# Kernel tuning notes

Hardware: AMD Instinct MI355X
Metric: run time of the kernel (lower is better)

Reference implementation:

```python
"""Hybrid bidirectional encoder trunk: DEPTH layers of a Hymba-style parallel-head-group block.

Each layer:
  h = RMSNorm(x)
  z = h @ w_in                       (one combined projection, columns partitioned among head groups)
  A: windowed GQA (+-128 tokens, banded 128-blocks) with QK-norm, partial rotary, per-head sink logit
  B: chunked gMLP spatial gating   u * (W_s LN(v) + b) over chunks of 128 positions, one W_s per head
  C: Conformer conv module         GLU -> depthwise conv (31, centred) -> LayerNorm -> swish
  x = x + w_out( concat_g RMSNorm_g(out_g) )   (w_out rows also act as the conv module's final pointwise proj)
  x = x + SwiGLU(RMSNorm(x))
  x = x + (p[i] @ w_ple_proj) * sigmoid(RMSNorm(x) @ w_ple_gate)

Inputs: x (BATCH, SEQ, D_MODEL) f32, p (DEPTH, BATCH, SEQ, 256) f32, positions (BATCH, SEQ) int32,
plus per-layer parameters stacked on a leading DEPTH axis.
Output: (BATCH, SEQ, D_MODEL).
"""
import math
import jax, jax.numpy as jnp
from jax import lax

D_MODEL = 1024
BATCH = 8
SEQ = 4096
DEPTH = 2

HEAD_DIM = 64
D_MIX = D_MODEL
ATTN_WIDTH = D_MIX // 2
ATTN_Q_HEADS = ATTN_WIDTH // HEAD_DIM
ATTN_KV_HEADS = ATTN_Q_HEADS // 4
ATTN_GROUP = ATTN_Q_HEADS // ATTN_KV_HEADS
KV_WIDTH = ATTN_KV_HEADS * HEAD_DIM
WINDOW = 128
BLOCK = 128
ROPE_THETA = 500000.0
ROT_DIM = HEAD_DIM // 4
GM_WIDTH = D_MIX // 4
GM_HEADS = GM_WIDTH // HEAD_DIM
CHUNK = 128
CONV_CH = D_MIX - ATTN_WIDTH - GM_WIDTH
CONV_WIDTH = 31
CONV_PAD = CONV_WIDTH // 2
D_FF = ((8 * D_MODEL // 3 + 255) // 256) * 256
PLE_DIM = 256
EPS = 1e-6
NEG_INF = -1e30

Q_OFF = 0
K_OFF = Q_OFF + ATTN_WIDTH
V_OFF = K_OFF + KV_WIDTH
GM_OFF = V_OFF + KV_WIDTH
CONV_OFF = GM_OFF + 2 * GM_WIDTH
IN_COLS = CONV_OFF + 2 * CONV_CH


def rms_norm(x, g):
    xf = x.astype(jnp.float32)
    y = xf * lax.rsqrt(jnp.mean(xf * xf, axis=-1, keepdims=True) + EPS)
    return (y * g.astype(jnp.float32)).astype(x.dtype)


def layer_norm(x, g, b):
    xf = x.astype(jnp.float32)
    mu = jnp.mean(xf, axis=-1, keepdims=True)
    xc = xf - mu
    y = xc * lax.rsqrt(jnp.mean(xc * xc, axis=-1, keepdims=True) + EPS)
    return (y * g.astype(jnp.float32) + b.astype(jnp.float32)).astype(x.dtype)


def rope_tables(positions):
    inv_freq = ROPE_THETA ** (-jnp.arange(0, ROT_DIM, 2, dtype=jnp.float32) / ROT_DIM)
    ang = positions.astype(jnp.float32)[..., None] * inv_freq
    return jnp.cos(ang)[:, :, None, :], jnp.sin(ang)[:, :, None, :]


def apply_partial_rope(x, cos, sin):
    xr = x[..., :ROT_DIM].astype(jnp.float32)
    half = ROT_DIM // 2
    x1, x2 = xr[..., :half], xr[..., half:]
    rot = jnp.concatenate([x1 * cos - x2 * sin, x2 * cos + x1 * sin], axis=-1)
    return jnp.concatenate([rot.astype(x.dtype), x[..., ROT_DIM:]], axis=-1)


def band_mask(n_blocks, seq):
    qi = jnp.arange(BLOCK)[:, None]
    kj = jnp.arange(3 * BLOCK)[None, :]
    rel = kj - BLOCK - qi
    in_band = jnp.abs(rel) <= WINDOW
    key_abs = jnp.arange(n_blocks)[:, None, None] * BLOCK - BLOCK + kj[None]
    in_range = (key_abs >= 0) & (key_abs < seq)
    return in_band[None] & in_range


def windowed_gqa_with_sink(q, k, v, sink):
    B, S = q.shape[0], q.shape[1]
    nb = S // BLOCK
    qb = q.reshape(B, nb, BLOCK, ATTN_KV_HEADS, ATTN_GROUP, HEAD_DIM)
    pad = ((0, 0), (BLOCK, BLOCK), (0, 0), (0, 0))
    kp = jnp.pad(k, pad).reshape(B, nb + 2, BLOCK, ATTN_KV_HEADS, HEAD_DIM)
    vp = jnp.pad(v, pad).reshape(B, nb + 2, BLOCK, ATTN_KV_HEADS, HEAD_DIM)
    kw = jnp.concatenate([kp[:, :-2], kp[:, 1:-1], kp[:, 2:]], axis=2)
    vw = jnp.concatenate([vp[:, :-2], vp[:, 1:-1], vp[:, 2:]], axis=2)
    s = jnp.einsum('bnqhgd,bnkhd->bnhgqk', qb, kw,
                   preferred_element_type=jnp.float32) * (1.0 / math.sqrt(HEAD_DIM))
    mask = band_mask(nb, S)[None, :, None, None]
    s = jnp.where(mask, s, NEG_INF)
    sink_l = sink.astype(jnp.float32).reshape(ATTN_KV_HEADS, ATTN_GROUP)[None, None, :, :, None, None]
    m = jnp.maximum(jnp.max(s, axis=-1, keepdims=True), sink_l)
    e = jnp.exp(s - m)
    denom = jnp.sum(e, axis=-1, keepdims=True) + jnp.exp(sink_l - m)
    pr = (e / denom).astype(v.dtype)
    o = jnp.einsum('bnhgqk,bnkhd->bnqhgd', pr, vw)
    return o.reshape(B, S, ATTN_WIDTH)


def spatial_gating(uv, ln_g, ln_b, ws, bs):
    B, S = uv.shape[0], uv.shape[1]
    u, v = uv[..., :GM_WIDTH], uv[..., GM_WIDTH:]
    v = layer_norm(v, ln_g, ln_b)
    vb = v.reshape(B, S // CHUNK, CHUNK, GM_HEADS, HEAD_DIM)
    sg = jnp.einsum('hpq,bnqhd->bnphd', ws, vb) + bs.T[None, None, :, :, None]
    return u * sg.reshape(B, S, GM_WIDTH)


def conformer_conv(ag, conv_w, conv_b, ln_g, ln_b):
    a, g = ag[..., :CONV_CH], ag[..., CONV_CH:]
    glu = a * jax.nn.sigmoid(g)
    y = lax.conv_general_dilated(glu, conv_w[:, None, :], window_strides=(1,),
                                 padding=[(CONV_PAD, CONV_PAD)],
                                 dimension_numbers=('NWC', 'WIO', 'NWC'),
                                 feature_group_count=CONV_CH) + conv_b
    y = layer_norm(y, ln_g, ln_b)
    return jax.nn.silu(y)


def setup_inputs(seed: int = 0) -> dict:
    key = jax.random.key(seed)
    ks = jax.random.split(key, 24)
    f32 = jnp.float32

    def nrm(k, shape, scale):
        return jax.random.normal(k, shape, f32) * scale

    def gain(k, shape):
        return 1.0 + 0.02 * jax.random.normal(k, shape, f32)

    x = jax.random.normal(ks[0], (BATCH, SEQ, D_MODEL), f32)
    p = jax.random.normal(ks[1], (DEPTH, BATCH, SEQ, PLE_DIM), f32)
    positions = jnp.broadcast_to(jnp.arange(SEQ, dtype=jnp.int32), (BATCH, SEQ))
    return {
        "x": x,
        "p": p,
        "positions": positions,
        "norm_mix_g": gain(ks[2], (DEPTH, D_MODEL)),
        "w_in": nrm(ks[3], (DEPTH, D_MODEL, IN_COLS), D_MODEL ** -0.5),
        "q_norm_g": gain(ks[4], (DEPTH, HEAD_DIM)),
        "k_norm_g": gain(ks[5], (DEPTH, HEAD_DIM)),
        "sink": nrm(ks[6], (DEPTH, ATTN_Q_HEADS), 0.5),
        "gm_ln_g": gain(ks[7], (DEPTH, GM_WIDTH)),
        "gm_ln_b": nrm(ks[8], (DEPTH, GM_WIDTH), 0.02),
        "gm_ws": nrm(ks[9], (DEPTH, GM_HEADS, CHUNK, CHUNK), CHUNK ** -0.5),
        "gm_bs": gain(ks[10], (DEPTH, GM_HEADS, CHUNK)),
        "conv_w": nrm(ks[11], (DEPTH, CONV_WIDTH, CONV_CH), CONV_WIDTH ** -0.5),
        "conv_b": nrm(ks[12], (DEPTH, CONV_CH), 0.02),
        "conv_ln_g": gain(ks[13], (DEPTH, CONV_CH)),
        "conv_ln_b": nrm(ks[14], (DEPTH, CONV_CH), 0.02),
        "out_norm_g": gain(ks[15], (DEPTH, D_MIX)),
        "w_out": nrm(ks[16], (DEPTH, D_MIX, D_MODEL), D_MIX ** -0.5),
        "norm_ffn_g": gain(ks[17], (DEPTH, D_MODEL)),
        "w_gate_up": nrm(ks[18], (DEPTH, D_MODEL, 2 * D_FF), D_MODEL ** -0.5),
        "w_down": nrm(ks[19], (DEPTH, D_FF, D_MODEL), D_FF ** -0.5),
        "ple_norm_g": gain(ks[20], (DEPTH, D_MODEL)),
        "w_ple_gate": nrm(ks[21], (DEPTH, D_MODEL, D_MODEL), D_MODEL ** -0.5),
        "w_ple_proj": nrm(ks[22], (DEPTH, PLE_DIM, D_MODEL), PLE_DIM ** -0.5),
    }


def reference(x, p, positions, norm_mix_g, w_in, q_norm_g, k_norm_g, sink,
              gm_ln_g, gm_ln_b, gm_ws, gm_bs, conv_w, conv_b, conv_ln_g, conv_ln_b,
              out_norm_g, w_out, norm_ffn_g, w_gate_up, w_down,
              ple_norm_g, w_ple_gate, w_ple_proj):
    B, S = x.shape[0], x.shape[1]
    cos, sin = rope_tables(positions)
    for i in range(DEPTH):
        h = rms_norm(x, norm_mix_g[i])
        z = h @ w_in[i]

        q = z[..., Q_OFF:K_OFF].reshape(B, S, ATTN_Q_HEADS, HEAD_DIM)
        k = z[..., K_OFF:V_OFF].reshape(B, S, ATTN_KV_HEADS, HEAD_DIM)
        v = z[..., V_OFF:GM_OFF].reshape(B, S, ATTN_KV_HEADS, HEAD_DIM)
        q = apply_partial_rope(rms_norm(q, q_norm_g[i]), cos, sin)
        k = apply_partial_rope(rms_norm(k, k_norm_g[i]), cos, sin)
        o_attn = windowed_gqa_with_sink(q, k, v, sink[i])

        uv = jax.nn.gelu(z[..., GM_OFF:CONV_OFF], approximate=False)
        o_gm = spatial_gating(uv, gm_ln_g[i], gm_ln_b[i], gm_ws[i], gm_bs[i])

        o_conv = conformer_conv(z[..., CONV_OFF:IN_COLS], conv_w[i], conv_b[i],
                                conv_ln_g[i], conv_ln_b[i])

        g_out = out_norm_g[i]
        merged = jnp.concatenate([
            rms_norm(o_attn, g_out[:ATTN_WIDTH]),
            rms_norm(o_gm, g_out[ATTN_WIDTH:ATTN_WIDTH + GM_WIDTH]),
            rms_norm(o_conv, g_out[ATTN_WIDTH + GM_WIDTH:]),
        ], axis=-1)
        x = x + merged @ w_out[i]

        hf = rms_norm(x, norm_ffn_g[i]) @ w_gate_up[i]
        x = x + (jax.nn.silu(hf[..., :D_FF]) * hf[..., D_FF:]) @ w_down[i]

        gate = jax.nn.sigmoid(rms_norm(x, ple_norm_g[i]) @ w_ple_gate[i])
        x = x + (p[i] @ w_ple_proj[i]) * gate
    return x
```

## Files before the change

kernel.hip:

```cpp
#include <hip/hip_runtime.h>
#include <cstdio>
#include <cstdint>
#include <type_traits>

#ifndef REP_GU
#define REP_GU 1
#endif
#ifndef REP_IP
#define REP_IP 1
#endif
#ifndef REP_MIX
#define REP_MIX 1
#endif
#ifndef REPEAT_STEP
#define REPEAT_STEP -1
#endif
#ifndef ATT_STAGGER
#define ATT_STAGGER 40
#endif
#ifndef MK_N_LAUNCHES
#define MK_N_LAUNCHES 1
#endif

constexpr int D_MODEL = 1024, BATCH = 8, SEQ = 4096, DEPTH = 2, M = BATCH * SEQ;
// ... 14 lines not shown
constexpr size_t MiB = 1u << 20;
constexpr size_t WS_CTL = 0, CTL_ZERO_BYTES = 1 * MiB;
constexpr size_t WS_COS = 1 * MiB, WS_SIN = 2 * MiB;
constexpr size_t WS_PARTA = 3 * MiB, WS_PARTB = 5 * MiB;
constexpr size_t WS_VSTAT = 7 * MiB;
constexpr size_t WS_ARSTD = 7 * MiB;
constexpr size_t WS_WSBF = 7 * MiB + 512 * 1024;
constexpr size_t WS_W = 8 * MiB, W_LAYER = 24 * MiB + 512 * 1024;
constexpr size_t WO_IN = 0, WO_OUT = 3 * MiB + 512 * 1024, WO_GU = 5 * MiB + 512 * 1024, WO_DOWN = 16 * MiB + 512 * 1024, WO_PG = 22 * MiB, WO_PP = 24 * MiB;
static_assert(WS_W + 2 * W_LAYER <= 64 * MiB, "weight copies end below xbf");
constexpr size_t WS_XBF = 64 * MiB;
constexpr size_t WS_PJ = 128 * MiB;
constexpr size_t WS_PBF = 192 * MiB;
constexpr size_t WS_R1 = 224 * MiB;
constexpr size_t WS_Q = WS_R1, WS_K = WS_R1 + 32 * MiB, WS_V = WS_R1 + 40 * MiB, WS_U = WS_R1 + 48 * MiB, WS_VV = WS_R1 + 64 * MiB, WS_GLU = WS_R1 + 80 * MiB;
constexpr size_t WS_MERGED = WS_R1 + 96 * MiB;
constexpr size_t WS_XBF2 = 400 * MiB;
constexpr size_t WS_ACT = WS_R1;
constexpr size_t WS_X8 = 464 * MiB;
constexpr size_t WS_END = 496 * MiB;

typedef unsigned short bf16;
typedef float f32x4 __attribute__((ext_vector_type(4)));
typedef unsigned u32x4 __attribute__((ext_vector_type(4)));
typedef unsigned u32x2 __attribute__((ext_vector_type(2)));
#define LAS __attribute__((address_space(3)))
#define GAS __attribute__((address_space(1)))
typedef GAS unsigned gu32;
#define RLX_AGENT __ATOMIC_RELAXED, __HIP_MEMORY_SCOPE_AGENT

__device__ __forceinline__ unsigned f2bf(float f) { unsigned u = __builtin_bit_cast(unsigned, f); return (u + 0x7fffu + ((u >> 16) & 1u)) >> 16; }
// ... 66 lines not shown
        unsigned* bar = b.bar;
        __builtin_amdgcn_s_waitcnt(0);
        unsigned nloc = b.st[0], nx = b.st[1];
        if (nloc == 0u) { xcd_barrier_complete(bar, b.x, nloc, nx); b.st[0] = nloc; b.st[1] = nx; }
        const unsigned old = xb_add(&bar[XB_XSUB(b.x)], 1u);
        const unsigned gen = old / nloc;
        if (old + 1u == (gen + 1u) * nloc) {
            __builtin_amdgcn_fence(__ATOMIC_RELEASE, "agent");
            asm volatile("s_waitcnt vmcnt(0)" ::: "memory");
            (void)xb_add(&bar[XB_TOP], 1u);
        }
        XB_SPIN(xb_ld(&bar[XB_TOP]) < (gen + 1u) * nx, bar);
        __builtin_amdgcn_fence(__ATOMIC_ACQUIRE, "agent");
        asm volatile("s_waitcnt vmcnt(0)" ::: "memory");
    }
    __syncthreads();
}

namespace pg8 {
#define PG8_LAS __attribute__((address_space(3)))
typedef unsigned short bf16_t;
typedef short bf16x8 __attribute__((ext_vector_type(8)));
typedef float f32x4 __attribute__((ext_vector_type(4)));
typedef unsigned u32x4 __attribute__((ext_vector_type(4)));
constexpr int BM = 256, BK = 64, HALF = 128, HTB = HALF * BK * 2  , STAGE_BYTES = 8 * HTB, NXCD = 8, WGM = 8;

__host__ __device__ __forceinline__ int lds_byte(int r, int c) { const int st = (r >> 4) * 2 + (c >> 5), rr = r & 15, cc = c & 31, ob = rr * 64 + cc * 2; return st * 1024 + (ob ^ (((ob >> 9) & 1) << 5)); }
__host__ __device__ __forceinline__ void stage_rc(int b, int& R, int& C) { const int st = b / 1024, sb = b % 1024, swz = sb ^ (((sb >> 9) & 1) << 5); R = (st >> 1) * 16 + swz / 64; C = (st & 1) * 32 + (swz % 64) / 2; }
__host__ __device__ __forceinline__ int perm32(int rho) { const int n = rho >> 4, i = rho & 15; return 8 * (i >> 2) + 4 * n + (i & 3); }

// ... 131 lines not shown
                    *(u32x4*)(O + (size_t)row * 256) = pack8(a0 * sigm4(g0), a1 * sigm4(g1)); }
        }
    }
};
struct EpiStore {
    static constexpr bool PERM = true, AFTER_DRAIN = false;
    bf16_t* O; int ldc;
    __device__ __forceinline__ void operator()(const f32x4 (&acc)[2][2][4][2], const Unit& u, int wr, int wc, int fr, int fq) const {
        asm volatile("" : "+v"(fr), "+v"(fq));
        const int rowb = u.pm * BM + wr * 64 + fr, colb = u.pn * BM + wc * 32 + 8 * fq;
#pragma unroll
        for (int ai = 0; ai < 2; ++ai)
#pragma unroll
            for (int m = 0; m < 4; ++m) { const int row = rowb + ai * HALF + m * 16;
#pragma unroll
                for (int bj = 0; bj < 2; ++bj) *(u32x4*)((unsigned char*)O + tiled_off(row, 2 * (colb + HALF * bj), 2 * ldc)) = pack8(acc[ai][bj][m][0], acc[ai][bj][m][1]); }
    }
};
struct EpiGateUp {
    static constexpr bool PERM = true, AFTER_DRAIN = false;
    RstdTab rt; unsigned char* ACT;
    __device__ __forceinline__ void operator()(const f32x4 (&acc)[2][2][4][2], const Unit& u, int wr, int wc, int fr, int fq) const {
        asm volatile("" : "+v"(fr), "+v"(fq));
        const int rowb = u.pm * BM + wr * 64 + fr;
        float rs[2][4]; epi_rstd(rt, u.pm, wr * 64 + fr, rs);
        const int cb = 128 * u.pn + wc * 32 + 8 * fq; const bool f8t = 128 * u.pn < DOWN_K8;
        const int bc = f8t ? cb : DOWN_K8 + 2 * (cb - DOWN_K8);
#pragma unroll
        for (int ai = 0; ai < 2; ++ai)
#pragma unroll
            for (int m = 0; m < 4; ++m) { const int row = rowb + ai * HALF + m * 16; const float r = rs[ai][m];
// ... 10 lines not shown
    }
};
__device__ __forceinline__ f32x4 unpk_lo(const u32x4 w) { return (f32x4){__builtin_bit_cast(float, w.x << 16), __builtin_bit_cast(float, w.x & 0xffff0000u), __builtin_bit_cast(float, w.y << 16), __builtin_bit_cast(float, w.y & 0xffff0000u)}; }
__device__ __forceinline__ f32x4 unpk_hi(const u32x4 w) { return (f32x4){__builtin_bit_cast(float, w.z << 16), __builtin_bit_cast(float, w.z & 0xffff0000u), __builtin_bit_cast(float, w.w << 16), __builtin_bit_cast(float, w.w & 0xffff0000u)}; }
template <int MODE, bool OF32, bool ROWSC = false, bool X8 = false> struct EpiResid {
    static constexpr bool PERM = true, AFTER_DRAIN = false;
    const bf16_t* xin_bf; float* xout_f; bf16_t* xbf; const bf16_t* pj; RstdTab rt; float* part_out; unsigned char* x8;
    __device__ __forceinline__ void operator()(const f32x4 (&acc)[2][2][4][2], const Unit& u, int wr, int wc, int fr, int fq) const {
        asm volatile("" : "+v"(fr), "+v"(fq));
        const int rowb = u.pm * BM + wr * 64 + fr, colb = u.pn * BM + wc * 32 + 8 * fq;
        float rs[2][4];
        if (MODE == 1 || ROWSC) epi_rstd(rt, u.pm, wr * 64 + fr, rs);
        constexpr int PD = 2, NS = PD + 1;
        u32x4 xs[NS][2], ps[NS][2];
#define EPR_ISSUE(rg) do { const int row_ = rowb + ((rg) >> 2) * HALF + ((rg) & 3) * 16; _Pragma("unroll") for (int bj = 0; bj < 2; ++bj) { const size_t o_ = tiled_off(row_, 2 * (colb + HALF * bj), 2048); \
            xs[(rg) % NS][bj] = *(const u32x4*)((const unsigned char*)xin_bf + o_); if (MODE == 1) ps[(rg) % NS][bj] = *(const u32x4*)((const unsigned char*)pj + o_); } } while (0)
#pragma unroll
        for (int rg = 0; rg < PD; ++rg) EPR_ISSUE(rg);
#pragma unroll
        for (int rg = 0; rg < 8; ++rg) { const int ai = rg >> 2, m = rg & 3;
                if (rg + PD < 8) EPR_ISSUE(rg + PD);
                asm volatile("" ::: "memory");
                const int row = rowb + ai * HALF + m * 16; const size_t off = (size_t)row * 1024 + colb; float ss = 0.f;
#pragma unroll
                for (int bj = 0; bj < 2; ++bj) {
                    const size_t offt = tiled_off(row, 2 * (colb + HALF * bj), 2048);
                    const u32x4 xw = xs[rg % NS][bj];
                    const f32x4 x0 = unpk_lo(xw), x1 = unpk_hi(xw);
                    f32x4 o0, o1;
                    if (MODE == 0) { if (ROWSC || X8) { const float r = ROWSC ? rs[ai][m] : (1.0f / W8_SCALE); o0 = x0 + acc[ai][bj][m][0] * r; o1 = x1 + acc[ai][bj][m][1] * r; } else { o0 = x0 + acc[ai][bj][m][0]; o1 = x1 + acc[ai][bj][m][1]; } }
                    else { const u32x4 pw = ps[rg % NS][bj]; const float r = X8 ? rs[ai][m] * (1.0f / W8_SCALE) : rs[ai][m];
                        o0 = x0 + unpk_lo(pw) * sigm4(acc[ai][bj][m][0] * r); o1 = x1 + unpk_hi(pw) * sigm4(acc[ai][bj][m][1] * r); }
                    if (OF32) { *(f32x4*)(xout_f + off + HALF * bj) = o0; *(f32x4*)(xout_f + off + HALF * bj + 4) = o1; }
                    else *(u32x4*)((unsigned char*)xbf + offt) = pack8(o0, o1);
                    if (X8 && MODE == 0) *(u32x2_*)(x8 + tiled_off(row, colb + HALF * bj, 1024)) = pack8_fp8(o0, o1);
                    ss += dot4(o0) + dot4(o1);
                }
                if (!OF32) { ss = xsum_16_32(ss);
                    if (fq == 0) part_out[(size_t)(4 * u.pn + wc) * M + row] = ss; }
                asm volatile("" ::: "memory"); }
#undef EPR_ISSUE
    }
};
template <class Epi, class Sched, bool ALIGN_EPI = false, bool SP2 = false, int F8M = 0, bool ATILED = false>
__device__ __forceinline__ void gemm_phase(PG8_LAS unsigned char* lds, const Gemm g, const Sched& S, const Epi& E, const int tid_in, const TabJob tj = TabJob{nullptr, 0}, const RstdTab tab = RstdTab{-1, -1, -1, -1, nullptr}) {
    int tid_ = tid_in; asm volatile("" : "+v"(tid_));
    const int tid = tid_, wid = __builtin_amdgcn_readfirstlane(tid >> 6), lane = tid & 63, wr = wid >> 2, wc = wid & 3, fr = lane & 15, fq = lane >> 4;
    const int K = g.K, nt = K / BK;
// ... 136 lines not shown
    double ts = 1.0, tc = 1.0;
#pragma unroll
    for (int k = 14; k >= 1; --k) { ts = 1.0 - ts * r2 * (1.0 / (double)((2 * k) * (2 * k + 1))); tc = 1.0 - tc * r2 * (1.0 / (double)((2 * k - 1) * (2 * k))); }
    s = r * ts; c = tc;
}
__device__ __forceinline__ void step_prologue(const Ctx& C) {
    {
        const float* x = C.fin(I_X);
        bf16* xbf = (bf16*)(C.ws + WS_XBF); float* part = (float*)(C.ws + WS_PARTA);
        constexpr int RPW = 4;
        for (int m0 = C.gw * RPW; m0 < M; m0 += C.ngw * RPW) {
            f32x4 v[RPW][4]; float srow = 0.f;
#pragma unroll
            for (int r = 0; r < RPW; ++r)
#pragma unroll
                for (int j = 0; j < 4; ++j) v[r][j] = *((const f32x4*)(x + (size_t)(m0 + r) * D_MODEL) + C.lane + 64 * j);
#pragma unroll
            for (int r = 0; r < RPW; ++r) {
                float s = 0.f;
#pragma unroll
                for (int j = 0; j < 4; ++j) { const f32x4 t = v[r][j]; s += (t.x * t.x + t.y * t.y) + (t.z * t.z + t.w * t.w); u32x2 w; w.x = pk2(t.x, t.y); w.y = pk2(t.z, t.w); *(u32x2*)((unsigned char*)xbf + tiled_off(m0 + r, 8 * (C.lane + 64 * j), 2 * D_MODEL)) = w; }
                s = wave_sum(s); srow = (C.lane == r) ? s : srow;
            }
            if (C.lane < RPW) part[m0 + C.lane] = srow;
        }
    }
    {
        const f32x4* p4 = (const f32x4*)C.fin(I_P); u32x2* o = (u32x2*)(C.ws + WS_PBF);
        constexpr size_t n4 = (size_t)DEPTH * M * PLE_DIM / 4;
        for (size_t i0 = C.gtid; i0 < n4; i0 += (size_t)C.ngt * 8) {
            f32x4 v[8];
#pragma unroll
            for (int k = 0; k < 8; ++k) { const size_t i = i0 + (size_t)k * C.ngt; v[k] = p4[i < n4 ? i : n4 - 1]; }
#pragma unroll
            for (int k = 0; k < 8; ++k) { const size_t i = i0 + (size_t)k * C.ngt; if (i < n4) { u32x2 w; w.x = pk2(v[k].x, v[k].y); w.y = pk2(v[k].z, v[k].w); o[i] = w; } }
        }
    }
    {
        const int* pos = (const int*)C.a->in[I_POS]; float* ct = (float*)(C.ws + WS_COS); float* st = (float*)(C.ws + WS_SIN);
        const float invf[8] = {1.0f, 0.1939227432012558f, 0.03760603070259094f, 0.007292664609849453f, 0.0014142135623842478f, 0.00027424818836152554f, 5.318296098266728e-05f, 1.0313386155758053e-05f};
        for (int i = C.gtid; i < M * 8; i += C.ngt) {
            const int m = i >> 3, j = i & 7;
            float fr = 1.0f;
#pragma unroll
            for (int q = 0; q < 8; ++q) fr = (j == q) ? invf[q] : fr;
            const float ang = (float)pos[m] * fr;
            const double a = (double)ang, k = __builtin_rint(a * 0.15915494309189535);
            const double r = (a - k * 6.283185307179586) - k * 2.4492935982947064e-16;
            double s, c; dsincos(r, s, c);
            ct[i] = (float)c; st[i] = (float)s;
        }
    }
}

__device__ __forceinline__ int dperm16(int e) { return (e < 16) ? (8 * ((e >> 2) & 1) + 4 * (e >> 3) + (e & 3)) : e; }
template <bool F8 = false>
__device__ __forceinline__ void wprep_item(const float* __restrict__ W, int ldw, const float* __restrict__ gain, unsigned char* WT, size_t rowbytes, int kbyte0, float scale, int k0, int nsrc0, int drow0, bool permq, LAS float* scr, int lane) {
    float wv[32];
#pragma unroll
    for (int i = 0; i < 32; ++i) { const int kk = 2 * i + (lane >> 5); wv[i] = W[(size_t)(k0 + kk) * ldw + nsrc0 + (lane & 31)]; }
#pragma unroll
    for (int i = 0; i < 32; ++i) { const int kk = 2 * i + (lane >> 5); const float g = gain ? gain[k0 + kk] * scale : scale; scr[kk * 33 + (lane & 31)] = wv[i] * g; }
    asm volatile("s_waitcnt lgkmcnt(0)" ::: "memory");
    const int c = lane & 7;
#pragma unroll
    for (int j = 0; j < 4; ++j) { const int e = (lane >> 3) + 8 * j, sc = permq ? dperm16(e) : e; const LAS float* sp = scr + (8 * c) * 33 + sc;
        unsigned char* dst = WT + (size_t)(drow0 + e) * rowbytes + kbyte0;
        if constexpr (F8) *(u32x2*)(dst + 8 * c) = pg8::pack8_fp8((f32x4){sp[0 * 33], sp[1 * 33], sp[2 * 33], sp[3 * 33]}, (f32x4){sp[4 * 33], sp[5 * 33], sp[6 * 33], sp[7 * 33]});
        else { u32x4 o; o.x = pk2(sp[0 * 33], sp[1 * 33]); o.y = pk2(sp[2 * 33], sp[3 * 33]); o.z = pk2(sp[4 * 33], sp[5 * 33]); o.w = pk2(sp[6 * 33], sp[7 * 33]);
            *(u32x4*)(dst + 16 * c) = o; } }
    asm volatile("s_waitcnt lgkmcnt(0)" ::: "memory");
}
__device__ __forceinline__ void inproj_src(int gi, int& nsrc0, bool& permq) {
    const int c0 = 32 * gi, pn = c0 >> 8, r = c0 & 255, bj = r >> 7, wc = (r >> 5) & 3;
    permq = false;
    if (pn < 2) { nsrc0 = Q_OFF + 64 * (4 * pn + wc) + 32 * bj; permq = (bj == 0); }
    else if (pn == 2) { if (wc < 2) { nsrc0 = K_OFF + 64 * wc + 32 * bj; permq = (bj == 0); } else nsrc0 = V_OFF + 64 * (wc - 2) + 32 * bj; }
    else if (pn == 3) nsrc0 = GM_OFF + r;
    else if (pn == 4) nsrc0 = GM_OFF + 256 + r;
    else nsrc0 = CONV_OFF + 256 * bj + 128 * (pn - 5) + 32 * wc;
}
__device__ __forceinline__ void step_wprep(const Ctx& C) {
    LAS float* scr = (LAS float*)(C.lds + C.wave * 16384);
    constexpr int I_IN = 16 * (IN_COLS / 32), I_OUT = 16 * 32, I_GU = 16 * (2 * D_FF / 32), I_DOWN = (D_FF / 64) * 32, I_PG = 16 * 32, I_PP = 4 * 32, I_LAYER = I_IN + I_OUT + I_GU + I_DOWN + I_PG + I_PP;
    for (int it = C.gw; it < DEPTH * I_LAYER; it += C.ngw) {
        const int l = it / I_LAYER; int r = it % I_LAYER;
        bf16* WL = (bf16*)(C.ws + WS_W + (size_t)l * W_LAYER);
        if (r < I_IN) { const int gi = r % (IN_COLS / 32), kb = r / (IN_COLS / 32); int ns; bool pq; inproj_src(gi, ns, pq);
            wprep_item(C.fin(I_W_IN, (size_t)l * D_MODEL * IN_COLS), IN_COLS, C.fin(I_NORM_MIX_G, (size_t)l * D_MODEL), (unsigned char*)WL + WO_IN, D_MODEL * 2, 128 * kb, 1.0f, 64 * kb, ns, 32 * gi, pq, scr, C.lane); continue; } r -= I_IN;
        if (r < I_OUT) { const int gi = r % 32, kb = r / 32;
            wprep_item(C.fin(I_W_OUT, (size_t)l * D_MODEL * D_MODEL), D_MODEL, C.fin(I_OUT_NORM_G, (size_t)l * D_MODEL), (unsigned char*)WL + WO_OUT, D_MODEL * 2, 128 * kb, 1.0f, 64 * kb, 32 * gi, 32 * gi, false, scr, C.lane); continue; } r -= I_OUT;
        if (r < I_GU) { const int gi = r % (2 * D_FF / 32), kb = r / (2 * D_FF / 32); const int c0 = 32 * gi, pn = c0 >> 8, rr = c0 & 255, bj = rr >> 7;
            wprep_item(C.fin(I_W_GU, (size_t)l * D_MODEL * 2 * D_FF), 2 * D_FF, C.fin(I_NORM_FFN_G, (size_t)l * D_MODEL), (unsigned char*)WL + WO_GU, D_MODEL * 2, 128 * kb, 1.0f, 64 * kb, bj * D_FF + 128 * pn + (rr & 127), 32 * gi, false, scr, C.lane); continue; } r -= I_GU;
        if (r < I_DOWN) { const int gi = r % 32, kb = r / 32;
            if (64 * kb < DOWN_K8) wprep_item<true>(C.fin(I_W_DOWN, (size_t)l * D_FF * D_MODEL), D_MODEL, nullptr, (unsigned char*)WL + WO_DOWN, ACT_ROW_BYTES, 64 * kb, pg8::W8_SCALE, 64 * kb, 32 * gi, 32 * gi, false, scr, C.lane);
            else wprep_item(C.fin(I_W_DOWN, (size_t)l * D_FF * D_MODEL), D_MODEL, nullptr, (unsigned char*)WL + WO_DOWN, ACT_ROW_BYTES, DOWN_K8 + 2 * (64 * kb - DOWN_K8), pg8::W8_SCALE, 64 * kb, 32 * gi, 32 * gi, false, scr, C.lane); continue; } r -= I_DOWN;
        if (r < I_PG) { const int gi = r % 32, kb = r / 32;
            wprep_item<true>(C.fin(I_W_PG, (size_t)l * D_MODEL * D_MODEL), D_MODEL, C.fin(I_PLE_NORM_G, (size_t)l * D_MODEL), (unsigned char*)WL + WO_PG, D_MODEL, 64 * kb, pg8::W8_SCALE, 64 * kb, 32 * gi, 32 * gi, false, scr, C.lane); continue; } r -= I_PG;
        { const int gi = r % 32, kb = r / 32;
            wprep_item(C.fin(I_W_PP, (size_t)l * PLE_DIM * D_MODEL), D_MODEL, nullptr, (unsigned char*)WL + WO_PP, PLE_DIM * 2, 128 * kb, 1.0f, 64 * kb, 32 * gi, 32 * gi, false, scr, C.lane); }
    }
    {
        const f32x4* w4 = (const f32x4*)C.fin(I_GM_WS); u32x2* o = (u32x2*)(C.ws + WS_WSBF);
        for (int i = C.gtid; i < DEPTH * GM_HEADS * CHUNK * CHUNK / 4; i += C.ngt) { const f32x4 v = w4[i]; u32x2 w; w.x = pk2(v.x, v.y); w.y = pk2(v.z, v.w); o[i] = w; }
    }
}

__device__ __forceinline__ const pg8::bf16_t* wcopy(const Ctx& C, int l, size_t off) { return (const pg8::bf16_t*)(C.ws + WS_W + (size_t)l * W_LAYER + off); }
struct PjOrder {
    int c, G;
    __device__ __forceinline__ bool next(int i, pg8::Unit& u) const {
        constexpr int NU = (M / 256) * (D_MODEL / 256);
        if (G == 256) { if (c < 128) { if (i >= 1) return false; u.pm = c; u.pn = 3; return true; } if (i >= 3) return false; u.pm = c - 128; u.pn = i; return true; }
        const int L = i * G + c; if (L >= NU) return false; u.pm = L >> 2; u.pn = L & 3; return true;
    }
    __device__ __forceinline__ void a_ready(const pg8::Unit&) const {}
    __device__ __forceinline__ void done(const pg8::Unit&) const {}
};
__device__ __forceinline__ void step_inproj_opt(const Ctx& C, int l, const float* part) {
    {
        pg8::Gemm g{(const pg8::bf16_t*)(C.ws + (l == 0 ? WS_XBF : WS_XBF2)), wcopy(C, l, WO_IN), M, IN_COLS, D_MODEL};
        pg8::StaticOrder S; S.init(M, IN_COLS, (int)gridDim.x, (int)blockIdx.x);
        const pg8::RstdTab rt = pg8::table_slots(C.lds, S); const pg8::TabJob tj{part, l == 0 ? 2 : 1};
        pg8::EpiInProj E{rt, C.ws, WS_Q, WS_K, WS_V, WS_U, WS_VV, WS_GLU, WS_COS, WS_SIN, C.fin(I_QG, l * 64), C.fin(I_KG, l * 64), C2};
        pg8::gemm_phase<pg8::EpiInProj, pg8::StaticOrder, true, true, 0, true>(C.lds, g, S, E, C.tid, tj, rt);
    }
    {
        pg8::Gemm g{(const pg8::bf16_t*)(C.ws + WS_PBF) + (size_t)l * M * PLE_DIM, wcopy(C, l, WO_PP), M, D_MODEL, PLE_DIM};
// ... 28 lines not shown
__device__ __forceinline__ unsigned cvtpk(float lo, float hi) { unsigned r; asm volatile("s_nop 1\n\tv_cvt_pk_bf16_f32 %0, %1, %2" : "=v"(r) : "v"(lo), "v"(hi)); return r; }
__device__ __forceinline__ u32x2 cvtpk2(const f32x4 p) { u32x2 r; asm volatile("s_nop 1\n\tv_cvt_pk_bf16_f32 %0, %2, %3\n\tv_cvt_pk_bf16_f32 %1, %4, %5" : "=&v"(r.x), "=&v"(r.y) : "v"(p.x), "v"(p.y), "v"(p.z), "v"(p.w)); return r; }
__device__ __forceinline__ float rsq_(float x) { return __builtin_amdgcn_rsqf(x); }
constexpr int CV_G = 0, CV_GROW = 512, CV_Y = 49152, CV_YROW = 1024, CV_W = 114688;
static_assert(CV_W + CONV_W * CONV_CH * 4 <= LDSCTL_OFF, "conv scratch below the LDS control words");
constexpr int GM_T = 0, GM_TROW = 272, GM_ST = 69632;
constexpr int AT_K = 0, AT_KROW = 128, AT_V = 49152, AT_VROW = 904, AT_O = 107008, AT_OROW = 272;
constexpr int MX_RA = 162304;
static_assert(AT_O + NWAVES * 16 * AT_OROW <= MX_RA && MX_RA + 512 <= LDSCTL_OFF, "mixer LDS map");
constexpr int AT_K_ = 0;
__device__ __forceinline__ void step_mixer_opt(const Ctx& C, int l) {
    const int w = C.wave;
    LAS unsigned char* const L = C.lds;
#define MIX_LANES() int tid = w * 64 + lane_id(); asm volatile("" : "+v"(tid)); const int lane = tid & 63, l15 = lane & 15, h4 = lane >> 4; (void)l15; (void)h4
    bf16* const MG = (bf16*)(C.ws + WS_MERGED);
    for (int rep_mix = 0; rep_mix < REP_MIX; ++rep_mix)
    for (int unit = blockIdx.x; unit < M / CHUNK; unit += gridDim.x) {
        const int m0 = unit * CHUNK, tpos0 = m0 & (SEQ - 1);
        {
            MIX_LANES();
            const bf16* Q = (const bf16*)(C.ws + WS_Q); const bf16* Kb = (const bf16*)(C.ws + WS_K); const bf16* V = (const bf16*)(C.ws + WS_V);
            const float* sink = C.fin(I_SINK, l * NQH);
            const int cidx = tpos0 >> 7;
            const bool edge = (cidx == 0) || (cidx == SEQ / CHUNK - 1);
            const int kb_lo = (cidx == 0) ? 8 - w : 0, kb_hi = (cidx == SEQ / CHUNK - 1) ? 16 - w : 17;
            const size_t qrow = (size_t)(m0 + 16 * w + l15);
            float ssq = 0.f;
            float bref; { const float gq = fabsf(C.fin(I_QG, l * 64)[lane]), gk = fabsf(C.fin(I_KG, l * 64)[lane]);
                float a = gq, b = gk;
                a = fmaxf(a, dpp_(a, 0xB1, 0xf, true)); a = fmaxf(a, dpp_(a, 0x4E, 0xf, true)); a = fmaxf(a, dpp_(a, 0x141, 0xf, true)); a = fmaxf(a, dpp_(a, 0x140, 0xf, true)); a = xmax_16_32(a);
                b = fmaxf(b, dpp_(b, 0xB1, 0xf, true)); b = fmaxf(b, dpp_(b, 0x4E, 0xf, true)); b = fmaxf(b, dpp_(b, 0x141, 0xf, true)); b = fmaxf(b, dpp_(b, 0x140, 0xf, true)); b = xmax_16_32(b);
                bref = __builtin_bit_cast(float, __builtin_amdgcn_readfirstlane(__builtin_bit_cast(int, 64.0f * C2 * 1.02f * a * b))); }
// ... 322 lines not shown
               if constexpr (l == DEPTH - 1) step_resid_opt<1, true, false, true>(C, X8A, D_MODEL / 2, wcopy(C, l, WO_PG), XB, XB2, pin, pot);
               else step_resid_opt<1, false, false, true>(C, X8A, D_MODEL / 2, wcopy(C, l, WO_PG), XB, XB2, pin, pot); }
    }
}
__device__ __forceinline__ Ctx make_ctx(const Args& args, int wave, LAS unsigned char* lds) {
    Ctx C; C.a = &args; C.ws = args.ws; C.out = args.out; C.lds = lds;
    C.lane = lane_id(); C.wave = wave; C.tid = wave * 64 + C.lane;
    C.gw = blockIdx.x * NWAVES + wave; C.ngw = gridDim.x * NWAVES; C.gtid = blockIdx.x * (NWAVES * 64) + C.tid; C.ngt = gridDim.x * NWAVES * 64;
    return C;
}
template <int S>
__device__ __forceinline__ void run_steps(const Args& args, int wave, LAS unsigned char* lds, const XcdBarrier& bar, int lo, int hi) {
    if constexpr (S < N_STEPS) {
        if (lo <= S && S < hi) {
            if (S == REPEAT_STEP) { { const Ctx C = make_ctx(args, wave, lds); run_step<S>(C); } xcd_barrier(bar, wave == 0 && lane_id() == 0); }
            { const Ctx C = make_ctx(args, wave, lds); run_step<S>(C); } if (S + 1 < hi) xcd_barrier(bar, wave == 0 && lane_id() == 0); }
        run_steps<S + 1>(args, wave, lds, bar, lo, hi);
    }
}

__global__ void __launch_bounds__(NWAVES * 64) __attribute__((amdgpu_waves_per_eu(2, 2))) mega(Args args) {
    extern __shared__ __attribute__((aligned(16))) unsigned char lds_raw[];
    LAS unsigned char* lds = (LAS unsigned char*)lds_raw;
    const int wave = __builtin_amdgcn_readfirstlane(threadIdx.x >> 6);
    volatile LAS unsigned* MISC = (volatile LAS unsigned*)(lds + MISC_OFF);
    for (int u = threadIdx.x; u < (LDS_BYTES - LDSCTL_OFF) / 4; u += NWAVES * 64) ((LAS unsigned*)(lds + LDSCTL_OFF))[u] = 0u;
    __syncthreads();
    unsigned* ctl = (unsigned*)(args.ws + WS_CTL);
    XcdBarrier bar; bar.bar = ctl + CW_BAR; bar.x = 0; bar.st = nullptr;
    const bool multi = (args.st_hi - args.st_lo) > 1;
    if (multi) bar = xcd_barrier_post(ctl + CW_BAR + args.li * XCD_BAR_WORDS, MISC + 8, wave == 0 && lane_id() == 0);
    run_steps<0>(args, wave, lds, bar, args.st_lo, args.st_hi);
}

extern "C" void kernel_launch(void* const* d_in, const int* in_sizes, int n_in, void* d_out, int out_size, void* d_ws, size_t ws_size, hipStream_t stream) {
    static int grid = 0;
    if (grid == 0) {
        if (n_in != N_IN || in_sizes[0] != M * D_MODEL || out_size != M * D_MODEL || ws_size < WS_END) {
            fprintf(stderr, "kernel_launch: shape/workspace mismatch (n_in %d, in0 %d, out %d, ws %zu, need %zu); nothing launched\n", n_in, n_in > 0 ? in_sizes[0] : -1, out_size, ws_size, (size_t)WS_END); grid = -1; return; }
        int dev = 0, cus = 0, per_cu = 0;
        if (hipGetDevice(&dev) != hipSuccess || hipDeviceGetAttribute(&cus, hipDeviceAttributeMultiprocessorCount, dev) != hipSuccess) { grid = -1; return; }
        if (hipFuncSetAttribute((const void*)mega, hipFuncAttributeMaxDynamicSharedMemorySize, LDS_BYTES) != hipSuccess) { fprintf(stderr, "kernel_launch: hipFuncSetAttribute failed\n"); grid = -1; return; }
        if (hipOccupancyMaxActiveBlocksPerMultiprocessor(&per_cu, (const void*)mega, NWAVES * 64, LDS_BYTES) != hipSuccess || per_cu < 1) { fprintf(stderr, "kernel_launch: occupancy query says %d blocks per CU; nothing launched\n", per_cu); (void)hipGetLastError(); grid = -1; return; }
        grid = cus;
    }
    if (grid < 0) return;
// ... 12 lines not shown
```

Baseline: 1.670 ms.

## Replace grid barriers with quad-local barriers and remap work units for locality

Replaces the full grid barrier between several per-layer steps with a barrier over a small group of four blocks that share row tiles, plus a neighbour wait and a global mixer-done counter. Work units in the mixer and residual GEMM are remapped so each group owns contiguous rows. It also moves the merged buffer so it no longer overlaps ACT, and switches many streaming loads and stores to nontemporal hints. The aim is to cut global synchronisation stalls and cache pollution, at the cost of complex dependency reasoning that could race.

```diff
diff --git a/kernel.hip b/kernel.hip
--- a/kernel.hip
+++ b/kernel.hip
@@ -52,7 +52,8 @@
 constexpr size_t WS_PBF = 192 * MiB;
 constexpr size_t WS_R1 = 224 * MiB;
 constexpr size_t WS_Q = WS_R1, WS_K = WS_R1 + 32 * MiB, WS_V = WS_R1 + 40 * MiB, WS_U = WS_R1 + 48 * MiB, WS_VV = WS_R1 + 64 * MiB, WS_GLU = WS_R1 + 80 * MiB;
-constexpr size_t WS_MERGED = WS_R1 + 96 * MiB;
+constexpr size_t WS_MERGED = WS_R1 + 112 * MiB;
+static_assert((size_t)M * ACT_ROW_BYTES <= 112 * MiB, "act overlays q..glu only");
 constexpr size_t WS_XBF2 = 400 * MiB;
 constexpr size_t WS_ACT = WS_R1;
 constexpr size_t WS_X8 = 464 * MiB;
@@ -149,6 +150,44 @@
         __builtin_amdgcn_fence(__ATOMIC_ACQUIRE, "agent");
         asm volatile("s_waitcnt vmcnt(0)" ::: "memory");
     }
+    __syncthreads();
+}
+
+constexpr int CW_XID = 16384, CW_QB = 20480;
+constexpr int CW_MDONE = 28672;
+__device__ __forceinline__ void quad_barrier(unsigned* ctl, volatile LAS unsigned* qs, unsigned xcc, unsigned k  , bool leader, bool count_mixer = false, int nb_qid = -1  ) {
+    asm volatile("s_waitcnt vmcnt(0)" ::: "memory");
+    __syncthreads();
+    if (leader) {
+        __builtin_amdgcn_s_waitcnt(0);
+        if (count_mixer) (void)xb_add(ctl + CW_MDONE, 1u);
+        const unsigned c = blockIdx.x, g = c & 7u, q = (c >> 3) & 7u;
+        unsigned nloc = qs[0], nx = qs[1];
+        if (nloc == 0u) {
+            const unsigned i0 = xb_ld(ctl + CW_XID + g + 8u * q), i1 = xb_ld(ctl + CW_XID + g + 8u * (q + 8u)), i2 = xb_ld(ctl + CW_XID + g + 8u * (q + 16u)), i3 = xb_ld(ctl + CW_XID + g + 8u * (q + 24u));
+            const unsigned me = xcc + 1u;
+            nloc = (i0 == me ? 1u : 0u) + (i1 == me ? 1u : 0u) + (i2 == me ? 1u : 0u) + (i3 == me ? 1u : 0u);
+            nx = 1u + (i1 != i0 ? 1u : 0u) + ((i2 != i0 && i2 != i1) ? 1u : 0u) + ((i3 != i0 && i3 != i1 && i3 != i2) ? 1u : 0u);
+            qs[0] = nloc; qs[1] = nx;
+        }
+        unsigned* qb = ctl + CW_QB + (g * 8u + q) * 64u;
+        const unsigned old = xb_add(&qb[xcc], 1u);
+        if (old + 1u == (k + 1u) * nloc) {
+            __builtin_amdgcn_fence(__ATOMIC_RELEASE, "agent");
+            asm volatile("s_waitcnt vmcnt(0)" ::: "memory");
+            (void)xb_add(&qb[32], 1u);
+        }
+        XB_SPIN(xb_ld(&qb[32]) < (k + 1u) * nx, ctl + CW_BAR);
+        __hip_atomic_store(&qb[33], k + 1u, __ATOMIC_RELAXED, __HIP_MEMORY_SCOPE_AGENT);
+        if (nb_qid >= 0) { unsigned* nb = ctl + CW_QB + (unsigned)nb_qid * 64u; XB_SPIN(xb_ld(&nb[33]) < k + 1u, ctl + CW_BAR); }
+        __builtin_amdgcn_fence(__ATOMIC_ACQUIRE, "agent");
+        asm volatile("s_waitcnt vmcnt(0)" ::: "memory");
+    }
+    __syncthreads();
+}
+
+__device__ __forceinline__ void mixer_done_wait(unsigned* ctl, unsigned target, bool leader) {
+    if (leader) { XB_SPIN(xb_ld(ctl + CW_MDONE) < target, ctl + CW_BAR); }
     __syncthreads();
 }
 
@@ -310,7 +349,7 @@
 #pragma unroll
             for (int m = 0; m < 4; ++m) { const int row = rowb + ai * HALF + m * 16;
 #pragma unroll
-                for (int bj = 0; bj < 2; ++bj) *(u32x4*)((unsigned char*)O + tiled_off(row, 2 * (colb + HALF * bj), 2 * ldc)) = pack8(acc[ai][bj][m][0], acc[ai][bj][m][1]); }
+                for (int bj = 0; bj < 2; ++bj) __builtin_nontemporal_store(pack8(acc[ai][bj][m][0], acc[ai][bj][m][1]), (u32x4*)((unsigned char*)O + tiled_off(row, 2 * (colb + HALF * bj), 2 * ldc))); }
     }
 };
 struct EpiGateUp {
@@ -351,7 +390,7 @@
         constexpr int PD = 2, NS = PD + 1;
         u32x4 xs[NS][2], ps[NS][2];
 #define EPR_ISSUE(rg) do { const int row_ = rowb + ((rg) >> 2) * HALF + ((rg) & 3) * 16; _Pragma("unroll") for (int bj = 0; bj < 2; ++bj) { const size_t o_ = tiled_off(row_, 2 * (colb + HALF * bj), 2048); \
-            xs[(rg) % NS][bj] = *(const u32x4*)((const unsigned char*)xin_bf + o_); if (MODE == 1) ps[(rg) % NS][bj] = *(const u32x4*)((const unsigned char*)pj + o_); } } while (0)
+            xs[(rg) % NS][bj] = __builtin_nontemporal_load((const u32x4*)((const unsigned char*)xin_bf + o_)); if (MODE == 1) ps[(rg) % NS][bj] = __builtin_nontemporal_load((const u32x4*)((const unsigned char*)pj + o_)); } } while (0)
 #pragma unroll
         for (int rg = 0; rg < PD; ++rg) EPR_ISSUE(rg);
 #pragma unroll
@@ -368,7 +407,7 @@
                     if (MODE == 0) { if (ROWSC || X8) { const float r = ROWSC ? rs[ai][m] : (1.0f / W8_SCALE); o0 = x0 + acc[ai][bj][m][0] * r; o1 = x1 + acc[ai][bj][m][1] * r; } else { o0 = x0 + acc[ai][bj][m][0]; o1 = x1 + acc[ai][bj][m][1]; } }
                     else { const u32x4 pw = ps[rg % NS][bj]; const float r = X8 ? rs[ai][m] * (1.0f / W8_SCALE) : rs[ai][m];
                         o0 = x0 + unpk_lo(pw) * sigm4(acc[ai][bj][m][0] * r); o1 = x1 + unpk_hi(pw) * sigm4(acc[ai][bj][m][1] * r); }
-                    if (OF32) { *(f32x4*)(xout_f + off + HALF * bj) = o0; *(f32x4*)(xout_f + off + HALF * bj + 4) = o1; }
+                    if (OF32) { __builtin_nontemporal_store(o0, (f32x4*)(xout_f + off + HALF * bj)); __builtin_nontemporal_store(o1, (f32x4*)(xout_f + off + HALF * bj + 4)); }
                     else *(u32x4*)((unsigned char*)xbf + offt) = pack8(o0, o1);
                     if (X8 && MODE == 0) *(u32x2_*)(x8 + tiled_off(row, colb + HALF * bj, 1024)) = pack8_fp8(o0, o1);
                     ss += dot4(o0) + dot4(o1);
@@ -535,7 +574,7 @@
 #pragma unroll
             for (int r = 0; r < RPW; ++r)
 #pragma unroll
-                for (int j = 0; j < 4; ++j) v[r][j] = *((const f32x4*)(x + (size_t)(m0 + r) * D_MODEL) + C.lane + 64 * j);
+                for (int j = 0; j < 4; ++j) v[r][j] = __builtin_nontemporal_load((const f32x4*)(x + (size_t)(m0 + r) * D_MODEL) + C.lane + 64 * j);
 #pragma unroll
             for (int r = 0; r < RPW; ++r) {
                 float s = 0.f;
@@ -552,9 +591,9 @@
         for (size_t i0 = C.gtid; i0 < n4; i0 += (size_t)C.ngt * 8) {
             f32x4 v[8];
 #pragma unroll
-            for (int k = 0; k < 8; ++k) { const size_t i = i0 + (size_t)k * C.ngt; v[k] = p4[i < n4 ? i : n4 - 1]; }
-#pragma unroll
-            for (int k = 0; k < 8; ++k) { const size_t i = i0 + (size_t)k * C.ngt; if (i < n4) { u32x2 w; w.x = pk2(v[k].x, v[k].y); w.y = pk2(v[k].z, v[k].w); o[i] = w; } }
+            for (int k = 0; k < 8; ++k) { const size_t i = i0 + (size_t)k * C.ngt; v[k] = __builtin_nontemporal_load(p4 + (i < n4 ? i : n4 - 1)); }
+#pragma unroll
+            for (int k = 0; k < 8; ++k) { const size_t i = i0 + (size_t)k * C.ngt; if (i < n4) { u32x2 w; w.x = pk2(v[k].x, v[k].y); w.y = pk2(v[k].z, v[k].w); if (i >= n4 / 2) __builtin_nontemporal_store(w, o + i); else o[i] = w; } }
         }
     }
     {
@@ -576,10 +615,10 @@
 
 __device__ __forceinline__ int dperm16(int e) { return (e < 16) ? (8 * ((e >> 2) & 1) + 4 * (e >> 3) + (e & 3)) : e; }
 template <bool F8 = false>
-__device__ __forceinline__ void wprep_item(const float* __restrict__ W, int ldw, const float* __restrict__ gain, unsigned char* WT, size_t rowbytes, int kbyte0, float scale, int k0, int nsrc0, int drow0, bool permq, LAS float* scr, int lane) {
+__device__ __forceinline__ void wprep_item(const float* __restrict__ W, int ldw, const float* __restrict__ gain, unsigned char* WT, size_t rowbytes, int kbyte0, float scale, int k0, int nsrc0, int drow0, bool permq, LAS float* scr, int lane, bool later = false) {
     float wv[32];
 #pragma unroll
-    for (int i = 0; i < 32; ++i) { const int kk = 2 * i + (lane >> 5); wv[i] = W[(size_t)(k0 + kk) * ldw + nsrc0 + (lane & 31)]; }
+    for (int i = 0; i < 32; ++i) { const int kk = 2 * i + (lane >> 5); wv[i] = __builtin_nontemporal_load(W + (size_t)(k0 + kk) * ldw + nsrc0 + (lane & 31)); }
 #pragma unroll
     for (int i = 0; i < 32; ++i) { const int kk = 2 * i + (lane >> 5); const float g = gain ? gain[k0 + kk] * scale : scale; scr[kk * 33 + (lane & 31)] = wv[i] * g; }
     asm volatile("s_waitcnt lgkmcnt(0)" ::: "memory");
@@ -587,9 +626,10 @@
 #pragma unroll
     for (int j = 0; j < 4; ++j) { const int e = (lane >> 3) + 8 * j, sc = permq ? dperm16(e) : e; const LAS float* sp = scr + (8 * c) * 33 + sc;
         unsigned char* dst = WT + (size_t)(drow0 + e) * rowbytes + kbyte0;
-        if constexpr (F8) *(u32x2*)(dst + 8 * c) = pg8::pack8_fp8((f32x4){sp[0 * 33], sp[1 * 33], sp[2 * 33], sp[3 * 33]}, (f32x4){sp[4 * 33], sp[5 * 33], sp[6 * 33], sp[7 * 33]});
+        if constexpr (F8) { const u32x2 o8 = pg8::pack8_fp8((f32x4){sp[0 * 33], sp[1 * 33], sp[2 * 33], sp[3 * 33]}, (f32x4){sp[4 * 33], sp[5 * 33], sp[6 * 33], sp[7 * 33]});
+            if (later) __builtin_nontemporal_store(o8, (u32x2*)(dst + 8 * c)); else *(u32x2*)(dst + 8 * c) = o8; }
         else { u32x4 o; o.x = pk2(sp[0 * 33], sp[1 * 33]); o.y = pk2(sp[2 * 33], sp[3 * 33]); o.z = pk2(sp[4 * 33], sp[5 * 33]); o.w = pk2(sp[6 * 33], sp[7 * 33]);
-            *(u32x4*)(dst + 16 * c) = o; } }
+            if (later) __builtin_nontemporal_store(o, (u32x4*)(dst + 16 * c)); else *(u32x4*)(dst + 16 * c) = o; } }
     asm volatile("s_waitcnt lgkmcnt(0)" ::: "memory");
 }
 __device__ __forceinline__ void inproj_src(int gi, int& nsrc0, bool& permq) {
@@ -608,18 +648,18 @@
         const int l = it / I_LAYER; int r = it % I_LAYER;
         bf16* WL = (bf16*)(C.ws + WS_W + (size_t)l * W_LAYER);
         if (r < I_IN) { const int gi = r % (IN_COLS / 32), kb = r / (IN_COLS / 32); int ns; bool pq; inproj_src(gi, ns, pq);
-            wprep_item(C.fin(I_W_IN, (size_t)l * D_MODEL * IN_COLS), IN_COLS, C.fin(I_NORM_MIX_G, (size_t)l * D_MODEL), (unsigned char*)WL + WO_IN, D_MODEL * 2, 128 * kb, 1.0f, 64 * kb, ns, 32 * gi, pq, scr, C.lane); continue; } r -= I_IN;
+            wprep_item(C.fin(I_W_IN, (size_t)l * D_MODEL * IN_COLS), IN_COLS, C.fin(I_NORM_MIX_G, (size_t)l * D_MODEL), (unsigned char*)WL + WO_IN, D_MODEL * 2, 128 * kb, 1.0f, 64 * kb, ns, 32 * gi, pq, scr, C.lane, l > 0); continue; } r -= I_IN;
         if (r < I_OUT) { const int gi = r % 32, kb = r / 32;
-            wprep_item(C.fin(I_W_OUT, (size_t)l * D_MODEL * D_MODEL), D_MODEL, C.fin(I_OUT_NORM_G, (size_t)l * D_MODEL), (unsigned char*)WL + WO_OUT, D_MODEL * 2, 128 * kb, 1.0f, 64 * kb, 32 * gi, 32 * gi, false, scr, C.lane); continue; } r -= I_OUT;
+            wprep_item(C.fin(I_W_OUT, (size_t)l * D_MODEL * D_MODEL), D_MODEL, C.fin(I_OUT_NORM_G, (size_t)l * D_MODEL), (unsigned char*)WL + WO_OUT, D_MODEL * 2, 128 * kb, 1.0f, 64 * kb, 32 * gi, 32 * gi, false, scr, C.lane, true); continue; } r -= I_OUT;
         if (r < I_GU) { const int gi = r % (2 * D_FF / 32), kb = r / (2 * D_FF / 32); const int c0 = 32 * gi, pn = c0 >> 8, rr = c0 & 255, bj = rr >> 7;
-            wprep_item(C.fin(I_W_GU, (size_t)l * D_MODEL * 2 * D_FF), 2 * D_FF, C.fin(I_NORM_FFN_G, (size_t)l * D_MODEL), (unsigned char*)WL + WO_GU, D_MODEL * 2, 128 * kb, 1.0f, 64 * kb, bj * D_FF + 128 * pn + (rr & 127), 32 * gi, false, scr, C.lane); continue; } r -= I_GU;
+            wprep_item(C.fin(I_W_GU, (size_t)l * D_MODEL * 2 * D_FF), 2 * D_FF, C.fin(I_NORM_FFN_G, (size_t)l * D_MODEL), (unsigned char*)WL + WO_GU, D_MODEL * 2, 128 * kb, 1.0f, 64 * kb, bj * D_FF + 128 * pn + (rr & 127), 32 * gi, false, scr, C.lane, true); continue; } r -= I_GU;
         if (r < I_DOWN) { const int gi = r % 32, kb = r / 32;
-            if (64 * kb < DOWN_K8) wprep_item<true>(C.fin(I_W_DOWN, (size_t)l * D_FF * D_MODEL), D_MODEL, nullptr, (unsigned char*)WL + WO_DOWN, ACT_ROW_BYTES, 64 * kb, pg8::W8_SCALE, 64 * kb, 32 * gi, 32 * gi, false, scr, C.lane);
-            else wprep_item(C.fin(I_W_DOWN, (size_t)l * D_FF * D_MODEL), D_MODEL, nullptr, (unsigned char*)WL + WO_DOWN, ACT_ROW_BYTES, DOWN_K8 + 2 * (64 * kb - DOWN_K8), pg8::W8_SCALE, 64 * kb, 32 * gi, 32 * gi, false, scr, C.lane); continue; } r -= I_DOWN;
+            if (64 * kb < DOWN_K8) wprep_item<true>(C.fin(I_W_DOWN, (size_t)l * D_FF * D_MODEL), D_MODEL, nullptr, (unsigned char*)WL + WO_DOWN, ACT_ROW_BYTES, 64 * kb, pg8::W8_SCALE, 64 * kb, 32 * gi, 32 * gi, false, scr, C.lane, true);
+            else wprep_item(C.fin(I_W_DOWN, (size_t)l * D_FF * D_MODEL), D_MODEL, nullptr, (unsigned char*)WL + WO_DOWN, ACT_ROW_BYTES, DOWN_K8 + 2 * (64 * kb - DOWN_K8), pg8::W8_SCALE, 64 * kb, 32 * gi, 32 * gi, false, scr, C.lane, true); continue; } r -= I_DOWN;
         if (r < I_PG) { const int gi = r % 32, kb = r / 32;
-            wprep_item<true>(C.fin(I_W_PG, (size_t)l * D_MODEL * D_MODEL), D_MODEL, C.fin(I_PLE_NORM_G, (size_t)l * D_MODEL), (unsigned char*)WL + WO_PG, D_MODEL, 64 * kb, pg8::W8_SCALE, 64 * kb, 32 * gi, 32 * gi, false, scr, C.lane); continue; } r -= I_PG;
+            wprep_item<true>(C.fin(I_W_PG, (size_t)l * D_MODEL * D_MODEL), D_MODEL, C.fin(I_PLE_NORM_G, (size_t)l * D_MODEL), (unsigned char*)WL + WO_PG, D_MODEL, 64 * kb, pg8::W8_SCALE, 64 * kb, 32 * gi, 32 * gi, false, scr, C.lane, true); continue; } r -= I_PG;
         { const int gi = r % 32, kb = r / 32;
-            wprep_item(C.fin(I_W_PP, (size_t)l * PLE_DIM * D_MODEL), D_MODEL, nullptr, (unsigned char*)WL + WO_PP, PLE_DIM * 2, 128 * kb, 1.0f, 64 * kb, 32 * gi, 32 * gi, false, scr, C.lane); }
+            wprep_item(C.fin(I_W_PP, (size_t)l * PLE_DIM * D_MODEL), D_MODEL, nullptr, (unsigned char*)WL + WO_PP, PLE_DIM * 2, 128 * kb, 1.0f, 64 * kb, 32 * gi, 32 * gi, false, scr, C.lane, l > 0); }
     }
     {
         const f32x4* w4 = (const f32x4*)C.fin(I_GM_WS); u32x2* o = (u32x2*)(C.ws + WS_WSBF);
@@ -632,7 +672,8 @@
     int c, G;
     __device__ __forceinline__ bool next(int i, pg8::Unit& u) const {
         constexpr int NU = (M / 256) * (D_MODEL / 256);
-        if (G == 256) { if (c < 128) { if (i >= 1) return false; u.pm = c; u.pn = 3; return true; } if (i >= 3) return false; u.pm = c - 128; u.pn = i; return true; }
+        if (G == 256) { const int pnl = 16 * (c & 7) + ((c >> 3) & 7) + 8 * ((c >> 6) & 1);
+            if (c < 128) { if (i >= 1) return false; u.pm = pnl; u.pn = 3; return true; } if (i >= 3) return false; u.pm = pnl; u.pn = i; return true; }
         const int L = i * G + c; if (L >= NU) return false; u.pm = L >> 2; u.pn = L & 3; return true;
     }
     __device__ __forceinline__ void a_ready(const pg8::Unit&) const {}
@@ -691,8 +732,9 @@
     LAS unsigned char* const L = C.lds;
 #define MIX_LANES() int tid = w * 64 + lane_id(); asm volatile("" : "+v"(tid)); const int lane = tid & 63, l15 = lane & 15, h4 = lane >> 4; (void)l15; (void)h4
     bf16* const MG = (bf16*)(C.ws + WS_MERGED);
+    const int unit0 = (gridDim.x == 256) ? 2 * (16 * ((int)blockIdx.x & 7) + (((int)blockIdx.x >> 3) & 7) + 8 * ((int)blockIdx.x >> 7)) + (((int)blockIdx.x >> 6) & 1) : (int)blockIdx.x;
     for (int rep_mix = 0; rep_mix < REP_MIX; ++rep_mix)
-    for (int unit = blockIdx.x; unit < M / CHUNK; unit += gridDim.x) {
+    for (int unit = unit0; unit < M / CHUNK; unit += gridDim.x) {
         const int m0 = unit * CHUNK, tpos0 = m0 & (SEQ - 1);
         {
             MIX_LANES();
@@ -1045,7 +1087,16 @@
     if constexpr (S < N_STEPS) {
         if (lo <= S && S < hi) {
             if (S == REPEAT_STEP) { { const Ctx C = make_ctx(args, wave, lds); run_step<S>(C); } xcd_barrier(bar, wave == 0 && lane_id() == 0); }
-            { const Ctx C = make_ctx(args, wave, lds); run_step<S>(C); } if (S + 1 < hi) xcd_barrier(bar, wave == 0 && lane_id() == 0); }
+            { constexpr int kq = (S >= 1) ? (S - 1) % STEPS_PER_LAYER : -1;
+              if (kq == 3 && gridDim.x == 256 && hi - lo > 1) mixer_done_wait((unsigned*)(args.ws + WS_CTL), 256u * (unsigned)((S - 1) / STEPS_PER_LAYER + 1), wave == 0 && lane_id() == 0); }
+            { const Ctx C = make_ctx(args, wave, lds); run_step<S>(C); }
+            if (S + 1 < hi) { constexpr int kk = (S >= 1) ? (S - 1) % STEPS_PER_LAYER : -1;
+                if (kk >= 0 && kk <= 4 && gridDim.x == 256) {
+                    int nb = -1;
+                    if (kk == 0) { const int c = (int)blockIdx.x, u = 2 * (16 * (c & 7) + ((c >> 3) & 7) + 8 * (c >> 7)) + ((c >> 6) & 1), pn_ = (u & 1) ? (u >> 1) + 1 : (u >> 1) - 1;
+                        if (pn_ >= 0 && pn_ < M / 256) nb = (pn_ >> 4) * 8 + (pn_ & 7); }
+                    quad_barrier((unsigned*)(args.ws + WS_CTL), (volatile LAS unsigned*)(lds + MISC_OFF) + 12, bar.x, (unsigned)(5 * ((S - 1) / STEPS_PER_LAYER) + kk), wave == 0 && lane_id() == 0, kk == 1, nb); }
+                else xcd_barrier(bar, wave == 0 && lane_id() == 0); } }
         run_steps<S + 1>(args, wave, lds, bar, lo, hi);
     }
 }
@@ -1060,7 +1111,8 @@
     unsigned* ctl = (unsigned*)(args.ws + WS_CTL);
     XcdBarrier bar; bar.bar = ctl + CW_BAR; bar.x = 0; bar.st = nullptr;
     const bool multi = (args.st_hi - args.st_lo) > 1;
-    if (multi) bar = xcd_barrier_post(ctl + CW_BAR + args.li * XCD_BAR_WORDS, MISC + 8, wave == 0 && lane_id() == 0);
+    if (multi) { bar = xcd_barrier_post(ctl + CW_BAR + args.li * XCD_BAR_WORDS, MISC + 8, wave == 0 && lane_id() == 0);
+        if (wave == 0 && lane_id() == 0) __hip_atomic_store(ctl + CW_XID + blockIdx.x, bar.x + 1u, __ATOMIC_RELAXED, __HIP_MEMORY_SCOPE_AGENT); }
     run_steps<0>(args, wave, lds, bar, args.st_lo, args.st_hi);
 }
 
```

Measured after the change: 1.575 ms. -5.7%, faster.
